# Kernel optimization log

Hardware: AMD Instinct MI355X
Metric: run time of the kernel (lower is better)

Reference implementation:

```python
"""Hybrid bidirectional encoder trunk (Griffin-style gated parallel merge of two token mixers).

One layer:
  u = RMSNorm_pre(x)
  proj = u @ w_in   (single combined projection; columns partitioned into
                     [attn q | attn k | attn v | rwkv slice | branch gates])
  A: banded windowed GQA (|t-s| <= 128) with ALiBi penalty and a learned per-head sink logit
  B: bidirectional RWKV-7 time mixing (one scan per direction, separate decay / in-context-rate params)
  merged = sigmoid(gate_A) * (A @ Wa) + sigmoid(gate_B) * (B @ Wb)
  x = x + RMSNorm_post(merged @ w_out)
  x = x + RMSNorm_post_ffn(ConvGLU(RMSNorm_pre_ffn(x)))   (centred depthwise conv, width 3)

Inputs:  x_prompt (BATCH, SEQ, D_MODEL), x_sample (DEC_BATCH, DEC_SEQ, D_MODEL), weights with leading DEPTH axis.
Outputs: (y_prompt (BATCH, SEQ, D_MODEL), y_sample (DEC_BATCH, DEC_SEQ, D_MODEL)).
"""
import math
import jax, jax.numpy as jnp
from jax import lax

D_MODEL = 1024
BATCH = 1
SEQ = 16384
DEPTH = 1
DEC_BATCH = 32
DEC_SEQ = 2048

ATT_H = 8
ATT_KV = 2
ATT_G = ATT_H // ATT_KV
ATT_HD = 64
ATT_W = ATT_H * ATT_HD
ATT_KV_W = ATT_KV * ATT_HD
WINDOW = 128
BLK = 128
ATT_SCALE = 1.0 / math.sqrt(ATT_HD)
RW_H = 8
RW_N = 64
RW_W = RW_H * RW_N
DECAY_LORA = 64
AAA_LORA = 64
GATE_LORA = 160
RW_MIX_W = 3 * RW_W + 2 * DECAY_LORA + 2 * AAA_LORA + GATE_LORA
GATE_W = 2 * D_MODEL
IN_W = ATT_W + 2 * ATT_KV_W + RW_MIX_W + GATE_W
D_FF = 2816
NORM_EPS = 1e-6
GN_EPS = 64e-5


def rms_norm(x, g):
    xf = x.astype(jnp.float32)
    y = xf * lax.rsqrt(jnp.mean(xf * xf, axis=-1, keepdims=True) + NORM_EPS)
    return (y * g.astype(jnp.float32)).astype(x.dtype)


def banded_gqa_alibi_sink(q, k, v, sink):
    B, T = q.shape[0], q.shape[1]
    nb = T // BLK
    kp = jnp.pad(k, ((0, 0), (BLK, BLK), (0, 0), (0, 0)))
    vp = jnp.pad(v, ((0, 0), (BLK, BLK), (0, 0), (0, 0)))
    slopes = jnp.exp2(-8.0 / ATT_H * jnp.arange(1, ATT_H + 1, dtype=jnp.float32)).reshape(ATT_KV, ATT_G)
    offs_q = jnp.arange(BLK)
    offs_k = jnp.arange(3 * BLK) - BLK
    dist = jnp.abs(offs_q[:, None] - offs_k[None, :])
    penalty = slopes[:, :, None, None] * dist.astype(jnp.float32)
    sink_b = sink.astype(jnp.float32).reshape(ATT_KV, ATT_G)[None, :, :, None, None]

    def block(i):
        start = i * BLK
        qb = lax.dynamic_slice_in_dim(q, start, BLK, axis=1)
        kb = lax.dynamic_slice_in_dim(kp, start, 3 * BLK, axis=1)
        vb = lax.dynamic_slice_in_dim(vp, start, 3 * BLK, axis=1)
        kpos = start - BLK + offs_k
        valid = (dist <= WINDOW) & ((kpos >= 0) & (kpos < T))[None, :]
        s = jnp.einsum('bqkgd,bskd->bkgqs', qb, kb).astype(jnp.float32) * ATT_SCALE - penalty
        s = jnp.where(valid, s, -jnp.inf)
        mx = jnp.maximum(jnp.max(s, axis=-1, keepdims=True), sink_b)
        p = jnp.exp(s - mx)
        den = jnp.sum(p, axis=-1, keepdims=True) + jnp.exp(sink_b - mx)
        return jnp.einsum('bkgqs,bskd->bqkgd', (p / den).astype(vb.dtype), vb)

    o = lax.map(block, jnp.arange(nb))
    return jnp.moveaxis(o, 0, 1).reshape(B, T, ATT_W)


def _heads(t):
    return t.reshape(t.shape[:-1] + (RW_H, RW_N))


def _scan_shared(t):
    tt = jnp.moveaxis(t, 1, 0)
    return jnp.stack([tt, tt[::-1]], axis=1)


def _scan_dir(t):
    tt = jnp.transpose(t, (1, 2, 0, 3, 4))
    return jnp.stack([tt[:, 0], tt[::-1, 1]], axis=1)


def _rwkv_step(S, inp):
    r, w, k, v, aa, bb = inp
    sa = jnp.einsum('dbhij,dbhj->dbhi', S, aa)
    S = S * w[..., None, :] + sa[..., :, None] * bb[..., None, :] + v[..., :, None] * k[..., None, :]
    y = jnp.einsum('dbhij,dbhj->dbhi', S, r)
    return S, y


def rwkv7_bidir(z, mu_prev, mu_next, w0, w2, a0, a2, g2, k_k, k_a, r_k, ln_w, ln_b):
    B, T, _ = z.shape
    z = z.astype(jnp.float32)
    zp = jnp.pad(z, ((0, 0), (1, 1), (0, 0)))
    z = z + mu_prev * (zp[:, :-2] - z) + mu_next * (zp[:, 2:] - z)
    o1 = RW_W; o2 = 2 * RW_W; o3 = 3 * RW_W
    o4 = o3 + 2 * DECAY_LORA; o5 = o4 + 2 * AAA_LORA
    r, k, v, wd, ad, gd = jnp.split(z, [o1, o2, o3, o4, o5], axis=-1)
    wd = wd.reshape(B, T, 2, DECAY_LORA)
    ad = ad.reshape(B, T, 2, AAA_LORA)
    w_log = -jax.nn.softplus(-(w0 + jnp.einsum('btdl,dlc->btdc', jnp.tanh(wd), w2))) - 0.5
    decay = jnp.exp(-jnp.exp(w_log))
    a = jax.nn.sigmoid(a0 + jnp.einsum('btdl,dlc->btdc', ad, a2))
    g = jnp.matmul(jax.nn.sigmoid(gd), g2)
    kk = _heads(k * k_k)
    kk = kk / jnp.maximum(jnp.sqrt(jnp.sum(kk * kk, axis=-1, keepdims=True)), 1e-12)
    k_dir = k[:, :, None, :] * (1.0 + (a - 1.0) * k_a)
    r_h, v_h = _heads(r), _heads(v)
    k_dir_h, decay_h, a_h = _heads(k_dir), _heads(decay), _heads(a)
    xs = (_scan_shared(r_h), _scan_dir(decay_h), _scan_dir(k_dir_h), _scan_shared(v_h),
          _scan_shared(-kk), _scan_dir(kk[:, :, None] * a_h))
    S0 = jnp.zeros((2, B, RW_H, RW_N, RW_N), jnp.float32)
    _, ys = lax.scan(_rwkv_step, S0, xs)
    y = jnp.moveaxis(ys[:, 0] + ys[::-1, 1], 0, 1)
    mu = jnp.mean(y, axis=-1, keepdims=True)
    var = jnp.mean(jnp.square(y - mu), axis=-1, keepdims=True)
    y = (y - mu) * lax.rsqrt(var + GN_EPS) * _heads(ln_w) + _heads(ln_b)
    bonus = jnp.sum(jnp.sum(r_h[:, :, None] * k_dir_h * r_k, axis=-1, keepdims=True), axis=2) * v_h
    return (y + bonus).reshape(B, T, RW_W) * g


def conv_glu_ffn(u, w_up, conv_w, conv_b, w_down):
    h = u @ w_up
    hp = jnp.pad(h, ((0, 0), (1, 1), (0, 0)))
    h = hp[:, :-2] * conv_w[0] + hp[:, 1:-1] * conv_w[1] + hp[:, 2:] * conv_w[2] + conv_b
    gate, up = jnp.split(h, 2, axis=-1)
    return (jax.nn.gelu(gate, approximate=True) * up) @ w_down


def encoder_layer(x, g_mix_pre, g_mix_post, g_ffn_pre, g_ffn_post, w_in, attn_sink,
                  rw_mu_prev, rw_mu_next, rw_w0, rw_w2, rw_a0, rw_a2, rw_g2, rw_k_k, rw_k_a,
                  rw_r_k, rw_ln_w, rw_ln_b, w_branch_attn, w_branch_rwkv, w_out,
                  w_ffn_up, ffn_conv_w, ffn_conv_b, w_ffn_down):
    B, T, _ = x.shape
    u = rms_norm(x, g_mix_pre)
    proj = u @ w_in
    c1 = ATT_W; c2 = c1 + ATT_KV_W; c3 = c2 + ATT_KV_W; c4 = c3 + RW_MIX_W
    q, k, v, z, gates = jnp.split(proj, [c1, c2, c3, c4], axis=-1)
    q = q.reshape(B, T, ATT_KV, ATT_G, ATT_HD)
    k = k.reshape(B, T, ATT_KV, ATT_HD)
    v = v.reshape(B, T, ATT_KV, ATT_HD)
    o_attn = banded_gqa_alibi_sink(q, k, v, attn_sink)
    o_rwkv = rwkv7_bidir(z, rw_mu_prev, rw_mu_next, rw_w0, rw_w2, rw_a0, rw_a2, rw_g2,
                         rw_k_k, rw_k_a, rw_r_k, rw_ln_w, rw_ln_b).astype(x.dtype)
    g_attn, g_rwkv = jnp.split(jax.nn.sigmoid(gates), 2, axis=-1)
    merged = g_attn * (o_attn @ w_branch_attn) + g_rwkv * (o_rwkv @ w_branch_rwkv)
    h = x + rms_norm(merged @ w_out, g_mix_post)
    f = conv_glu_ffn(rms_norm(h, g_ffn_pre), w_ffn_up, ffn_conv_w, ffn_conv_b, w_ffn_down)
    return h + rms_norm(f, g_ffn_post)


def setup_inputs(seed: int = 0) -> dict:
    key = jax.random.key(seed)
    ks = jax.random.split(key, 32)
    L = DEPTH
    f32 = jnp.float32

    def nrm(k, shape, scale):
        return jax.random.normal(k, shape, f32) * scale

    def unif(k, shape, lo, hi):
        return jax.random.uniform(k, shape, f32, minval=lo, maxval=hi)

    return {
        "x_prompt": nrm(ks[0], (BATCH, SEQ, D_MODEL), 1.0),
        "x_sample": nrm(ks[1], (DEC_BATCH, DEC_SEQ, D_MODEL), 1.0),
        "norm_mix_pre": 1.0 + nrm(ks[2], (L, D_MODEL), 0.02),
        "norm_mix_post": 1.0 + nrm(ks[3], (L, D_MODEL), 0.02),
        "norm_ffn_pre": 1.0 + nrm(ks[4], (L, D_MODEL), 0.02),
        "norm_ffn_post": 1.0 + nrm(ks[5], (L, D_MODEL), 0.02),
        "w_in": nrm(ks[6], (L, D_MODEL, IN_W), D_MODEL ** -0.5),
        "attn_sink": nrm(ks[7], (L, ATT_H), 0.5),
        "rw_mu_prev": unif(ks[8], (L, RW_MIX_W), 0.0, 0.5),
        "rw_mu_next": unif(ks[9], (L, RW_MIX_W), 0.0, 0.5),
        "rw_w0": unif(ks[10], (L, 2, RW_W), -5.0, -0.5),
        "rw_w2": nrm(ks[11], (L, 2, DECAY_LORA, RW_W), 0.1),
        "rw_a0": nrm(ks[12], (L, 2, RW_W), 0.1),
        "rw_a2": nrm(ks[13], (L, 2, AAA_LORA, RW_W), 0.5 * AAA_LORA ** -0.5),
        "rw_g2": nrm(ks[14], (L, GATE_LORA, RW_W), GATE_LORA ** -0.5),
        "rw_k_k": 0.85 + nrm(ks[15], (L, RW_W), 0.02),
        "rw_k_a": 1.0 + nrm(ks[16], (L, RW_W), 0.02),
        "rw_r_k": nrm(ks[17], (L, RW_H, RW_N), 0.1),
        "rw_ln_w": 1.0 + nrm(ks[18], (L, RW_W), 0.02),
        "rw_ln_b": nrm(ks[19], (L, RW_W), 0.02),
        "w_branch_attn": nrm(ks[20], (L, ATT_W, D_MODEL), ATT_W ** -0.5),
        "w_branch_rwkv": nrm(ks[21], (L, RW_W, D_MODEL), RW_W ** -0.5),
        "w_out": nrm(ks[22], (L, D_MODEL, D_MODEL), D_MODEL ** -0.5),
        "w_ffn_up": nrm(ks[23], (L, D_MODEL, 2 * D_FF), D_MODEL ** -0.5),
        "ffn_conv_w": nrm(ks[24], (L, 3, 2 * D_FF), 3.0 ** -0.5),
        "ffn_conv_b": nrm(ks[25], (L, 2 * D_FF), 0.02),
        "w_ffn_down": nrm(ks[26], (L, D_FF, D_MODEL), D_FF ** -0.5),
    }


def reference(x_prompt, x_sample, norm_mix_pre, norm_mix_post, norm_ffn_pre, norm_ffn_post,
              w_in, attn_sink, rw_mu_prev, rw_mu_next, rw_w0, rw_w2, rw_a0, rw_a2, rw_g2,
              rw_k_k, rw_k_a, rw_r_k, rw_ln_w, rw_ln_b, w_branch_attn, w_branch_rwkv, w_out,
              w_ffn_up, ffn_conv_w, ffn_conv_b, w_ffn_down):
    def run(x):
        h = x
        for l in range(DEPTH):
            h = encoder_layer(h, norm_mix_pre[l], norm_mix_post[l], norm_ffn_pre[l], norm_ffn_post[l],
                              w_in[l], attn_sink[l], rw_mu_prev[l], rw_mu_next[l], rw_w0[l], rw_w2[l],
                              rw_a0[l], rw_a2[l], rw_g2[l], rw_k_k[l], rw_k_a[l], rw_r_k[l],
                              rw_ln_w[l], rw_ln_b[l], w_branch_attn[l], w_branch_rwkv[l], w_out[l],
                              w_ffn_up[l], ffn_conv_w[l], ffn_conv_b[l], w_ffn_down[l])
        return h

    y_prompt = run(x_prompt)
    y_sample = run(x_sample)
    return (y_prompt, y_sample)
```

## Files before the change

kernel.hip:

```cpp
#include <hip/hip_runtime.h>
#include <hip/hip_cooperative_groups.h>
#include <cstdint>
#include <cstdio>
namespace cg = cooperative_groups;

#ifndef NAIVE_GEMM
#define NAIVE_GEMM 0
#endif
#ifndef NAIVE_TR
#define NAIVE_TR 0
#endif
#ifndef DUP_MASK
#define DUP_MASK 0
#endif
#ifndef COOP_MODE
#define COOP_MODE 1
#endif

typedef unsigned short bf16_t;
typedef short bf16x8 __attribute__((ext_vector_type(8)));
typedef short s16x4 __attribute__((ext_vector_type(4)));
typedef float f32x4 __attribute__((ext_vector_type(4)));
typedef float f32x2 __attribute__((ext_vector_type(2)));
typedef unsigned u32x4 __attribute__((ext_vector_type(4)));
typedef unsigned u32x2 __attribute__((ext_vector_type(2)));
typedef __bf16 bf16x2_t __attribute__((ext_vector_type(2)));
#define DI __device__ __forceinline__

constexpr int M_TOK = 81920, DM = 1024, T_P = 16384, T_S = 2048;
constexpr int IN_W = 4768, RWW = 512, DFF = 2816, ZW = 1952, ZLD = 2048, LINW = 416, QKVW = 768, SGW = 2048;
constexpr int HALF_ROWS = 40960;
constexpr int NTHR = 512, NWV = NTHR / 64;
constexpr size_t MBY = 1ull << 20;
constexpr size_t OFF_WZT = 0, OFF_WQGT = 4 * MBY, OFF_WAT = OFF_WQGT + 2816ull * 1024 * 2, OFF_WBT = OFF_WAT + MBY, OFF_WOT = OFF_WBT + MBY,
                 OFF_WUPT = OFF_WOT + 2 * MBY, OFF_WDNT = OFF_WUPT + 11 * MBY, OFF_W2T = 30 * MBY, OFF_A2T = OFF_W2T + 128 * 1024,
                 OFF_G2T = OFF_A2T + 128 * 1024;
constexpr size_t OFF_RSTDX = 32 * MBY, OFF_RSTDH = 33 * MBY;
constexpr size_t OFF_XB = 34 * MBY;
constexpr size_t OFF_R = 194 * MBY, OFF_V = 274 * MBY, OFF_NKK = 354 * MBY, OFF_BF = 434 * MBY  ;
constexpr size_t OFF_KSH = 594 * MBY, OFF_LIN = 674 * MBY, OFF_G = 739 * MBY, OFF_YS = 819 * MBY  ;
constexpr size_t OFF_ORW = OFF_KSH;
constexpr size_t OFF_QKV = 194 * MBY, OFF_OATT = 314 * MBY, OFF_MERGED = 394 * MBY, OFF_SG = 674 * MBY  ;
constexpr size_t OFF_MO = OFF_XB, OFF_HB = 194 * MBY, OFF_HUP = 354 * MBY  , OFF_ACT = 794 * MBY  , OFF_ACT1 = 34 * MBY  , OFF_F = 354 * MBY  ;
constexpr size_t SEG = (size_t)M_TOK * 512 * 2;

struct Params { const float* in[27]; float* out; unsigned char* ws; };

DI unsigned pk2(float lo, float hi) { f32x2 v = {lo, hi}; bf16x2_t b = __builtin_convertvector(v, bf16x2_t); return __builtin_bit_cast(unsigned, b); }
DI float lo2f(unsigned u) { return __uint_as_float(u << 16); }
DI float hi2f(unsigned u) { return __uint_as_float(u & 0xffff0000u); }
DI float bf2f(bf16_t v) { return __uint_as_float(((unsigned)v) << 16); }
DI void unpack8(const u32x4 u, float* f) { f[0] = lo2f(u.x); f[1] = hi2f(u.x); f[2] = lo2f(u.y); f[3] = hi2f(u.y); f[4] = lo2f(u.z); f[5] = hi2f(u.z); f[6] = lo2f(u.w); f[7] = hi2f(u.w); }
DI u32x4 pack8(const float* f) { u32x4 u; u.x = pk2(f[0], f[1]); u.y = pk2(f[2], f[3]); u.z = pk2(f[4], f[5]); u.w = pk2(f[6], f[7]); return u; }
DI float sigmoidf_(float x) { return 1.f / (1.f + __expf(-x)); }
DI float wave_sum(float v) {
#pragma unroll
  for (int o = 32; o >= 1; o >>= 1) v += __shfl_xor(v, o);
  return v;
}
DI void seq_of(int row, int& start, int& T) { if (row < T_P) { start = 0; T = T_P; } else { start = T_P + ((row - T_P) / T_S) * T_S; T = T_S; } }

DI void transpose_job(const float* __restrict__ src, int srcN, int K, int n0, int ncols, int ncols_pad, bf16_t* __restrict__ dst,
                              const float* __restrict__ scale, float* lds) {
  const int ntn = (ncols_pad + 63) / 64, ntk = (K + 63) / 64, tid = threadIdx.x;
  if (NAIVE_TR) {
    for (size_t idx = (size_t)blockIdx.x * NTHR + tid; idx < (size_t)ncols_pad * K; idx += (size_t)gridDim.x * NTHR) {
      const int n = (int)(idx / K), k = (int)(idx % K);
      float v = 0.f;
      if (n < ncols) { v = src[(size_t)k * srcN + n0 + n]; if (scale) v *= scale[k]; }
      dst[idx] = (bf16_t)(pk2(v, 0.f) & 0xffffu);
    }
    return;
  }
  for (int t = blockIdx.x; t < ntn * ntk; t += gridDim.x) {
    const int tk = t % ntk, tn = t / ntk;
// ... 115 lines not shown
#define NAIVE_GEMM 0
#endif
#ifndef NAIVE_TR
#define NAIVE_TR 0
#endif
template <int MT, int NT, class Epi>
DI void gemm_tile_naive(const bf16_t* A, int lda, const bf16_t* Bt, int ldb, int K, int row0, int col0, Epi& epi) {
  const int tid = threadIdx.x, lane = tid & 63, wid = tid >> 6, wm = wid >> 1, wn = wid & 1, fr = lane & 15, fq = lane >> 4;
  for (int i = 0; i < MT; ++i)
    for (int j = 0; j < NT; ++j) {
      const int row = row0 + wm * MT * 16 + i * 16 + fr, col = col0 + wn * NT * 16 + j * 16 + fq * 4;
      f32x4 acc = {0.f, 0.f, 0.f, 0.f};
      for (int k = 0; k < K; k += 8) {
        float a[8]; unpack8(*(const u32x4*)(A + (size_t)row * lda + k), a);
#pragma unroll
        for (int jj = 0; jj < 4; ++jj) { float b[8]; unpack8(*(const u32x4*)(Bt + (size_t)(col + jj) * ldb + k), b);
#pragma unroll
          for (int e = 0; e < 8; ++e) acc[jj] += a[e] * b[e]; }
      }
      epi(row, col, acc);
    }
}
DI void store4(bf16_t* ptr, f32x4 v) { u32x2 o; o.x = pk2(v.x, v.y); o.y = pk2(v.z, v.w); *(u32x2*)ptr = o; }
DI f32x4 load4(const bf16_t* ptr) { const u32x2 u = *(const u32x2*)ptr; return (f32x4){lo2f(u.x), hi2f(u.x), lo2f(u.y), hi2f(u.y)}; }

constexpr int GMT = 8, GNT = 4, GBM = 32 * GMT, GBN = 32 * GNT;

struct EpiScaleStore { bf16_t* O; int ldo; const float* rstd; int rowoff;
  DI void operator()(int row, int col, f32x4 v) { const float s = rstd[row]; store4(O + (size_t)(row - rowoff) * ldo + col, v * s); } };
struct EpiQG { bf16_t* qkv; bf16_t* sg; const float* rstd;
  DI void operator()(int row, int col, f32x4 v) { const float s = rstd[row]; v = v * s;
    if (col < QKVW) store4(qkv + (size_t)row * QKVW + col, v);
    else { f32x4 g = {sigmoidf_(v.x), sigmoidf_(v.y), sigmoidf_(v.z), sigmoidf_(v.w)}; store4(sg + (size_t)row * SGW + (col - QKVW), g); } } };
struct EpiW { bf16_t* O; const float* w0;
  DI void operator()(int row, int col, f32x4 v) { f32x4 o;
#pragma unroll
    for (int j = 0; j < 4; ++j) { const float x = w0[col + j] + v[j]; const float sp = fmaxf(-x, 0.f) + __logf(1.f + __expf(-fabsf(x)));
      const float e = __expf(-sp - 0.5f); o[j] = 1.f - __expf(-e); }
    store4(O + (size_t)row * RWW + col, o); } };
struct EpiA { bf16_t* KO; bf16_t* BO; const bf16_t* ksh; const bf16_t* nkk; const float* a0; const float* k_a;
  DI void operator()(int row, int col, f32x4 v) { const f32x4 k = load4(ksh + (size_t)row * RWW + col), nk = load4(nkk + (size_t)row * RWW + col); f32x4 ko, bo;
#pragma unroll
    for (int j = 0; j < 4; ++j) { const float a = sigmoidf_(a0[col + j] + v[j]); ko[j] = k[j] * (1.f + (a - 1.f) * k_a[col + j]); bo[j] = -nk[j] * a; }
    store4(KO + (size_t)row * RWW + col, ko); store4(BO + (size_t)row * RWW + col, bo); } };
struct EpiStore { bf16_t* O; int ldo;
  DI void operator()(int row, int col, f32x4 v) { store4(O + (size_t)row * ldo + col, v); } };
struct EpiMerge1 { bf16_t* O; const bf16_t* sg;
  DI void operator()(int row, int col, f32x4 v) { const f32x4 g = load4(sg + (size_t)row * SGW + col); store4(O + (size_t)row * DM + col, v * g); } };
struct EpiMerge2 { bf16_t* O; const bf16_t* sg;
  DI void operator()(int row, int col, f32x4 v) { const f32x4 g = load4(sg + (size_t)row * SGW + 1024 + col); bf16_t* o = O + (size_t)row * DM + col; const f32x4 prev = load4(o); store4(o, prev + v * g); } };

constexpr int LROW8 = 144, T8 = 256, STAGE8 = 2 * T8 * LROW8;
template <class Epi>
DI void gemm_tile8(const bf16_t* __restrict__ A, int lda, const bf16_t* __restrict__ Bt, int ldb, int K, int row0, int col0,
                   unsigned char* lds, Epi& epi) {
  const int tid = threadIdx.x, lane = tid & 63, wid = tid >> 6, wm = wid >> 2, wn = wid & 3, fr = lane & 15, fq = lane >> 4;
  f32x4 acc[8][4];
#pragma unroll
  for (int i = 0; i < 8; ++i)
#pragma unroll
    for (int j = 0; j < 4; ++j) acc[i][j] = (f32x4){0.f, 0.f, 0.f, 0.f};
  u32x4 ra[4], rb[4];
  const int lrow = tid >> 3, lkc = tid & 7;
  const bf16_t* ap = A + (size_t)(row0 + lrow) * lda + lkc * 8;
  const bf16_t* bp = Bt + (size_t)(col0 + lrow) * ldb + lkc * 8;
  const size_t astep = (size_t)64 * lda, bstep = (size_t)64 * ldb;
  unsigned char* wa = lds + lrow * LROW8 + lkc * 16;
  const int nk = K / 64, krem = K & 63;
#pragma unroll
  for (int i = 0; i < 4; ++i) ra[i] = *(const u32x4*)(ap + i * astep);
#pragma unroll
  for (int i = 0; i < 4; ++i) rb[i] = *(const u32x4*)(bp + i * bstep);
#pragma unroll
  for (int i = 0; i < 4; ++i) *(u32x4*)(wa + i * 64 * LROW8) = ra[i];
#pragma unroll
  for (int i = 0; i < 4; ++i) *(u32x4*)(wa + T8 * LROW8 + i * 64 * LROW8) = rb[i];
  __syncthreads();
  const int nkt = nk + (krem ? 1 : 0);
  for (int kt = 0; kt < nkt; ++kt) {
    const bool more = kt + 1 < nkt;
    const unsigned char* sa = lds + (kt & 1) * STAGE8 + (wm * 128 + fr) * LROW8 + fq * 16;
    const unsigned char* sb = lds + (kt & 1) * STAGE8 + T8 * LROW8 + (wn * 64 + fr) * LROW8 + fq * 16;
    const int nsub = (kt == nk) ? 1 : 2;
#pragma unroll
    for (int ks = 0; ks < 2; ++ks) {
      if (ks < nsub) {
        bf16x8 bfv[4];
#pragma unroll
        for (int j = 0; j < 4; ++j) bfv[j] = *(const bf16x8*)(sb + j * 16 * LROW8 + ks * 64);
#pragma unroll
        for (int ih = 0; ih < 2; ++ih) {
          bf16x8 af[4];
#pragma unroll
          for (int i = 0; i < 4; ++i) af[i] = *(const bf16x8*)(sa + (ih * 4 + i) * 16 * LROW8 + ks * 64);
#pragma unroll
          for (int i = 0; i < 4; ++i) {
#pragma unroll
            for (int j = 0; j < 4; ++j) acc[ih * 4 + i][j] = __builtin_amdgcn_mfma_f32_16x16x32_bf16(bfv[j], af[i], acc[ih * 4 + i][j], 0, 0, 0);
            if (ks == 0 && i == 1) {
              asm volatile("" ::: "memory");
              if (more) {
                const int koff = (kt + 1) * 64 - ((kt + 1 == nk && krem && lkc >= 4) ? 32 : 0);
                if (ih == 0) {
#pragma unroll
                  for (int q = 0; q < 4; ++q) ra[q] = *(const u32x4*)(ap + q * astep + koff);
                } else {
#pragma unroll
                  for (int q = 0; q < 4; ++q) rb[q] = *(const u32x4*)(bp + q * bstep + koff);
                }
              }
              asm volatile("" ::: "memory");
            }
          }
        }
      }
    }
    if (more) {
      unsigned char* da = wa + ((kt + 1) & 1) * STAGE8;
#pragma unroll
      for (int i = 0; i < 4; ++i) *(u32x4*)(da + i * 64 * LROW8) = ra[i];
#pragma unroll
      for (int i = 0; i < 4; ++i) *(u32x4*)(da + T8 * LROW8 + i * 64 * LROW8) = rb[i];
    }
    __syncthreads();
  }
#pragma unroll
  for (int i = 0; i < 8; ++i)
#pragma unroll
    for (int j = 0; j < 4; ++j) epi(row0 + wm * 128 + i * 16 + fr, col0 + wn * 64 + j * 16 + fq * 4, acc[i][j]);
}

DI void tile_of(int t, int ntm, int ntn, int& tm, int& tn) {
  const int G = gridDim.x;
  if ((G & 7) == 0 && (ntm & 31) == 0) {
    const int x = t & 7, l = (t >> 3), mper = ntm >> 3;
    const int gs = (mper & 7) == 0 ? 8 : 4;
    const int grp = l / (gs * ntn), r = l % (gs * ntn);
    tm = x * mper + grp * gs + (r % gs); tn = r / gs;
  } else { tm = t / ntn; tn = t % ntn; }
}
template <int MT = 0, class Epi>
DI void gemm_phase(const bf16_t* A, int lda, const bf16_t* Bt, int ldb, int K, int rows0, int nrows, int N, unsigned char* lds, Epi& epi, int rot = 0) {
  const int ntn = N / T8, ntm = nrows / T8;
  for (int t = (int)((blockIdx.x + rot) % gridDim.x); t < ntn * ntm; t += gridDim.x) {
    int tm, tn; tile_of(t, ntm, ntn, tm, tn);
// ... 205 lines not shown
#pragma unroll
        for (int j = 0; j < 4; ++j) acc[j] += *(const f32x4*)(P + m * 64 + fj + j * 4) * s;
      }
#pragma unroll
      for (int j = 0; j < 4; ++j) { nxt[fi * 65 + fj + j * 4] = acc[j].x; nxt[fi * 65 + fj + j * 4 + 1] = acc[j].y; nxt[fi * 65 + fj + j * 4 + 2] = acc[j].z; nxt[fi * 65 + fj + j * 4 + 3] = acc[j].w; }
      }
      __syncthreads();
      float* t2 = cur; cur = nxt; nxt = t2;
    }
    float S[64];
#pragma unroll
    for (int j = 0; j < 64; ++j) S[j] = cur[lane * 65 + j];
    const bf16_t* QB = (const bf16_t*)(ws + OFF_QB + (size_t)d * T_P * RWW * 2);
    bf16_t* YS = (bf16_t*)(ws + OFF_YS + (size_t)d * SEG);
#pragma unroll 1
    for (int i = c * CHL + sub * SUBL + wid; i < c * CHL + (sub + 1) * SUBL; i += NWV) {
      const int t = d ? T_P - 1 - i : i; const size_t o = (size_t)t * RWW + h * 64;
      float corr = 0.f;
#pragma unroll
      for (int c8 = 0; c8 < 8; ++c8) { float q[8]; unpack8(*(const u32x4*)(QB + o + c8 * 8), q);
#pragma unroll
        for (int e = 0; e < 8; ++e) corr += S[c8 * 8 + e] * q[e]; }
      const float y = bf2f(YS[o + lane]) + corr;
      YS[o + lane] = (bf16_t)(pk2(y, 0.f) & 0xffffu);
    }
  }
}

DI void phase_rwfinish(const Params& p) {
  unsigned char* ws = p.ws;
  const bf16_t* YF = (const bf16_t*)(ws + OFF_YS); const bf16_t* YB = (const bf16_t*)(ws + OFF_YS + SEG);
  const bf16_t* R = (const bf16_t*)(ws + OFF_R); const bf16_t* V = (const bf16_t*)(ws + OFF_V); const bf16_t* G = (const bf16_t*)(ws + OFF_G);
  const bf16_t* KF = (const bf16_t*)((const unsigned char*)p.out + 2 * SEG); const bf16_t* KB = (const bf16_t*)((const unsigned char*)p.out + 3 * SEG);
  bf16_t* O = (bf16_t*)(ws + OFF_ORW);
  const float* r_k = p.in[17]; const float* ln_w = p.in[18]; const float* ln_b = p.in[19];
  const int lane = threadIdx.x & 63, gw = blockIdx.x * NWV + (threadIdx.x >> 6), nw = gridDim.x * NWV;
  for (int it = gw; it < M_TOK * 2; it += nw) {
    const int row = it >> 1, ch = (it & 1) * 256 + lane * 4;
    const size_t o = (size_t)row * RWW + ch;
    const f32x4 yf = load4(YF + o), yb = load4(YB + o), r = load4(R + o), kf = load4(KF + o), kb = load4(KB + o), v = load4(V + o), g = load4(G + o);
    const f32x4 y = yf + yb;
    const f32x4 rk = *(const f32x4*)(r_k + ch);
    float s = y.x + y.y + y.z + y.w;
    const f32x4 bq = r * (kf + kb) * rk;
    float bs = bq.x + bq.y + bq.z + bq.w;
#pragma unroll
    for (int m = 1; m < 16; m <<= 1) { s += __shfl_xor(s, m); bs += __shfl_xor(bs, m); }
    const float mu = s * (1.f / 64.f);
    const f32x4 dv = y - mu;
    float q = dv.x * dv.x + dv.y * dv.y + dv.z * dv.z + dv.w * dv.w;
#pragma unroll
    for (int m = 1; m < 16; m <<= 1) q += __shfl_xor(q, m);
    const float rs = rsqrtf(q * (1.f / 64.f) + 64e-5f);
    const f32x4 lw = *(const f32x4*)(ln_w + ch), lb = *(const f32x4*)(ln_b + ch);
    const f32x4 res = (dv * rs * lw + lb + v * bs) * g;
    store4(O + o, res);
  }
}

DI void phase_attn(const Params& p, unsigned char* lds) {
  unsigned char* ws = p.ws;
  const bf16_t* qkv = (const bf16_t*)(ws + OFF_QKV);
  bf16_t* oatt = (bf16_t*)(ws + OFF_OATT);
  const int tid = threadIdx.x, lane = tid & 63, wid = tid >> 6, fr = lane & 15, fq = lane >> 4;
  const int kvh = wid >> 2;
  bf16_t* KsAll = (bf16_t*)lds; bf16_t* VtAll = (bf16_t*)(lds + 9216);
  const bf16_t* Ks = KsAll + kvh * (32 * 72);
  const bf16_t* Vt = VtAll + kvh * (64 * 36);
  const int njobs = M_TOK / 32;
  for (int job = blockIdx.x; job < njobs; job += gridDim.x) {
    const int q0 = job * 32;
    int start, T; seq_of(q0, start, T);
    const int h = wid;
    const float slope = exp2f(-(float)(h + 1)), sink = p.in[7][h];
    bf16x8 qf[2][2];
#pragma unroll
    for (int mt = 0; mt < 2; ++mt)
#pragma unroll
      for (int ks = 0; ks < 2; ++ks) qf[mt][ks] = *(const bf16x8*)(qkv + (size_t)(q0 + mt * 16 + fr) * QKVW + h * 64 + ks * 32 + fq * 8);
    f32x4 o[4][2];
#pragma unroll
    for (int a = 0; a < 4; ++a)
#pragma unroll
      for (int b = 0; b < 2; ++b) o[a][b] = (f32x4){0.f, 0.f, 0.f, 0.f};
    float mrun[2], lrun[2];
#pragma unroll
    for (int mt = 0; mt < 2; ++mt) { mrun[mt] = sink; lrun[mt] = fq == 0 ? 1.f : 0.f; }
#pragma unroll 1
    for (int kt = 0; kt < 9; ++kt) {
      const int kb = q0 - 128 + kt * 32, kbr = kb - start;
      if (kbr < 128 || kbr >= T + 128) continue;
      const bool phantom = kbr >= T;
      __syncthreads();
      {
        const int skv = tid >> 8, key = (tid & 255) >> 3, dc = tid & 7;
        const bf16_t* src = qkv + (size_t)(kb + key) * QKVW + 512 + skv * 64 + dc * 8;
// ... 25 lines not shown
#pragma unroll
          for (int j = 0; j < 4; ++j) {
            const int tk = kb + nt * 16 + fq * 4 + j; const int dist = tq > tk ? tq - tk : tk - tq;
            const float sc = dist <= 128 ? s[nt][j] * 0.125f - slope * (float)dist : -1e30f;
            s[nt][j] = sc; mx = fmaxf(mx, sc);
          }
        mx = fmaxf(mx, __shfl_xor(mx, 16)); mx = fmaxf(mx, __shfl_xor(mx, 32));
        const float mnew = fmaxf(mrun[mt], mx), alpha = __expf(mrun[mt] - mnew);
        mrun[mt] = mnew;
        float ls = 0.f;
#pragma unroll
        for (int nt = 0; nt < 2; ++nt)
#pragma unroll
          for (int j = 0; j < 4; ++j) { const float pe = __expf(s[nt][j] - mnew); s[nt][j] = pe; ls += pe; }
        lrun[mt] = lrun[mt] * alpha + ls;
#pragma unroll
        for (int dt = 0; dt < 4; ++dt) o[dt][mt] = o[dt][mt] * alpha;
        u32x4 pu; pu.x = pk2(s[0][0], s[0][1]); pu.y = pk2(s[0][2], s[0][3]); pu.z = pk2(s[1][0], s[1][1]); pu.w = pk2(s[1][2], s[1][3]);
        const bf16x8 pf = __builtin_bit_cast(bf16x8, pu);
#pragma unroll
        for (int dt = 0; dt < 4; ++dt) {
          const bf16_t* vrow = Vt + (dt * 16 + fr) * 36 + fq * 4;
          u32x4 vu; const u32x2 v0 = *(const u32x2*)(vrow), v1 = *(const u32x2*)(vrow + 16);
          vu.x = v0.x; vu.y = v0.y; vu.z = v1.x; vu.w = v1.y;
          o[dt][mt] = __builtin_amdgcn_mfma_f32_16x16x32_bf16(__builtin_bit_cast(bf16x8, vu), pf, o[dt][mt], 0, 0, 0);
        }
      }
    }
#pragma unroll
    for (int mt = 0; mt < 2; ++mt) {
      float l = lrun[mt]; l += __shfl_xor(l, 16); l += __shfl_xor(l, 32);
      const float inv = 1.f / l;
#pragma unroll
      for (int dt = 0; dt < 4; ++dt) store4(oatt + (size_t)(q0 + mt * 16 + fr) * 512 + h * 64 + dt * 16 + fq * 4, o[dt][mt] * inv);
    }
  }
}


#ifndef NAIVE_ATTN
#define NAIVE_ATTN 0
#endif
#ifndef NAIVE_SCAN
#define NAIVE_SCAN 0
#endif
DI void phase_attn_naive(const Params& p) {
  unsigned char* ws = p.ws;
  const bf16_t* qkv = (const bf16_t*)(ws + OFF_QKV);
  bf16_t* oatt = (bf16_t*)(ws + OFF_OATT);
  const int lane = threadIdx.x & 63, gw = blockIdx.x * NWV + (threadIdx.x >> 6), nw = gridDim.x * NWV;
  for (int item = gw; item < M_TOK * 8; item += nw) {
    const int row = item >> 3, h = item & 7, kvh = h >> 2;
    int start, T; seq_of(row, start, T);
    const float slope = exp2f(-(float)(h + 1)), sink = p.in[7][h];
    const float q = bf2f(qkv[(size_t)row * QKVW + h * 64 + lane]);
    const int lo = max(row - 128, start + 128), hi = min(row + 128, start + T + 127);
    float m = sink, l = 1.f, acc = 0.f;
    for (int s = lo; s <= hi; ++s) {
      const bool real = s < start + T;
      const float kx = real ? bf2f(qkv[(size_t)s * QKVW + 512 + kvh * 64 + lane]) : 0.f;
      const float vx = real ? bf2f(qkv[(size_t)s * QKVW + 640 + kvh * 64 + lane]) : 0.f;
      const int dist = row > s ? row - s : s - row;
      const float sc = wave_sum(q * kx) * 0.125f - slope * (float)dist;
      const float mnew = fmaxf(m, sc), alpha = __expf(m - mnew), pe = __expf(sc - mnew);
      l = l * alpha + pe; acc = acc * alpha + pe * vx; m = mnew;
    }
    oatt[(size_t)row * 512 + h * 64 + lane] = (bf16_t)(pk2(acc / l, 0.f) & 0xffffu);
  }
}
DI void phase_scan_naive(const Params& p) {
  unsigned char* ws = p.ws;
  const bf16_t* R = (const bf16_t*)(ws + OFF_R); const bf16_t* V = (const bf16_t*)(ws + OFF_V); const bf16_t* NKK = (const bf16_t*)(ws + OFF_NKK);
  const int wid = threadIdx.x >> 6, lane = threadIdx.x & 63;
  for (int chain = wid * gridDim.x + blockIdx.x; chain < 33 * 16; chain += 4 * gridDim.x) {
    const int seq = chain >> 4, hd = chain & 15, h = hd >> 1, d = hd & 1;
    const int start = seq == 0 ? 0 : T_P + (seq - 1) * T_S, T = seq == 0 ? T_P : T_S;
    const bf16_t* Wd = (const bf16_t*)((const unsigned char*)p.out + (size_t)d * SEG);
    const bf16_t* Kd = (const bf16_t*)((const unsigned char*)p.out + (size_t)(2 + d) * SEG);
    const bf16_t* Bd = (const bf16_t*)(ws + OFF_BF + (size_t)d * SEG);
    bf16_t* YS = (bf16_t*)(ws + OFF_YS + (size_t)d * SEG);
    float S[64];
#pragma unroll
    for (int j = 0; j < 64; ++j) S[j] = 0.f;
    for (int i = 0; i < T; ++i) {
      const int t = d ? T - 1 - i : i; const size_t o = (size_t)(start + t) * RWW + h * 64;
      const float v = bf2f(V[o + lane]);
      float sa = 0.f;
#pragma unroll
      for (int c = 0; c < 8; ++c) { float a[8]; unpack8(*(const u32x4*)(NKK + o + c * 8), a);
#pragma unroll
        for (int e = 0; e < 8; ++e) sa += S[c * 8 + e] * a[e]; }
      float y = 0.f;
#pragma unroll
      for (int c = 0; c < 8; ++c) { float w[8], k[8], b[8], r[8];
        unpack8(*(const u32x4*)(Wd + o + c * 8), w); unpack8(*(const u32x4*)(Kd + o + c * 8), k); unpack8(*(const u32x4*)(Bd + o + c * 8), b); unpack8(*(const u32x4*)(R + o + c * 8), r);
#pragma unroll
        for (int e = 0; e < 8; ++e) { const float sn = S[c * 8 + e] * (1.f - w[e]) + sa * b[e] + v * k[e]; S[c * 8 + e] = sn; y += sn * r[e]; } }
      YS[o + lane] = (bf16_t)(pk2(y, 0.f) & 0xffffu);
    }
  }
// ... 103 lines not shown
      }
      *(u32x4*)(ACT + (size_t)(lr0 + r) * DFF + c) = pack8(o);
#pragma unroll
      for (int part = 0; part < 2; ++part)
#pragma unroll
        for (int e = 0; e < 8; ++e) { prev[part][e] = cur[part][e]; cur[part][e] = nxt[part][e]; }
    }
  }
}

constexpr int NPHASE = 18;
constexpr int LDS_BYTES = 2 * STAGE8;
static_assert(LDS_BYTES >= 2 * 64 * 65 * 4 && LDS_BYTES >= 9216 + 64 * 68 * 2, "lds");

template <int PH>
DI void run_phase(const Params& p, unsigned char* lds) {
  unsigned char* ws = p.ws;
  if constexpr (PH == 0) phase_prep(p, lds);
  else if constexpr (PH == 1) { EpiScaleStore e{(bf16_t*)p.out, ZLD, (const float*)(ws + OFF_RSTDX), 0};
    gemm_phase((const bf16_t*)(ws + OFF_XB), DM, (const bf16_t*)(ws + OFF_WZT), DM, DM, 0, M_TOK, ZLD, lds, e); }
  else if constexpr (PH == 2) phase_rwprep(p);
  else if constexpr (PH == 3) {
#pragma unroll 1
    for (int d = 0; d < 2; ++d) {
      EpiW ew{(bf16_t*)((unsigned char*)p.out + (size_t)d * SEG), p.in[10] + d * 512};
      gemm_phase((const bf16_t*)(ws + OFF_LIN) + d * 64, LINW, (const bf16_t*)(ws + OFF_W2T) + d * 512 * 64, 64, 64, 0, M_TOK, RWW, lds, ew, d * 128);
      EpiA ea{(bf16_t*)((unsigned char*)p.out + (size_t)(2 + d) * SEG), (bf16_t*)(ws + OFF_BF + (size_t)d * SEG), (const bf16_t*)(ws + OFF_KSH),
              (const bf16_t*)(ws + OFF_NKK), p.in[12] + d * 512, p.in[16]};
      gemm_phase((const bf16_t*)(ws + OFF_LIN) + 128 + d * 64, LINW, (const bf16_t*)(ws + OFF_A2T) + d * 512 * 64, 64, 64, 0, M_TOK, RWW, lds, ea, 128 - d * 128);
    }
    EpiStore eg{(bf16_t*)(ws + OFF_G), RWW};
    gemm_phase((const bf16_t*)(ws + OFF_LIN) + 256, LINW, (const bf16_t*)(ws + OFF_G2T), 160, 160, 0, M_TOK, RWW, lds, eg);
  }
  else if constexpr (PH == 4) phase_scan(p, lds);
  else if constexpr (PH == 5) phase_scan_fix(p, lds);
  else if constexpr (PH == 6) phase_rwfinish(p);
  else if constexpr (PH == 7) { EpiQG e{(bf16_t*)(ws + OFF_QKV), (bf16_t*)(ws + OFF_SG), (const float*)(ws + OFF_RSTDX)};
    gemm_phase((const bf16_t*)(ws + OFF_XB), DM, (const bf16_t*)(ws + OFF_WQGT), DM, DM, 0, M_TOK, 2816, lds, e); }
  else if constexpr (PH == 8) { if (NAIVE_ATTN) phase_attn_naive(p); else phase_attn(p, lds); }
  else if constexpr (PH == 9) {
    EpiMerge1 e1{(bf16_t*)(ws + OFF_MERGED), (const bf16_t*)(ws + OFF_SG)};
    EpiMerge2 e2{(bf16_t*)(ws + OFF_MERGED), (const bf16_t*)(ws + OFF_SG)};
    const int ntn = DM / T8, ntm = M_TOK / T8;
    for (int t = blockIdx.x; t < ntn * ntm; t += gridDim.x) {
      int tm, tn; tile_of(t, ntm, ntn, tm, tn);
      gemm_tile8((const bf16_t*)(ws + OFF_OATT), 512, (const bf16_t*)(ws + OFF_WAT), 512, 512, tm * T8, tn * T8, lds, e1);
    }
    asm volatile("" ::: "memory");
    for (int t = blockIdx.x; t < ntn * ntm; t += gridDim.x) {
      int tm, tn; tile_of(t, ntm, ntn, tm, tn);
      gemm_tile8((const bf16_t*)(ws + OFF_ORW), 512, (const bf16_t*)(ws + OFF_WBT), 512, 512, tm * T8, tn * T8, lds, e2);
    }
  }
  else if constexpr (PH == 10) { EpiStore e{(bf16_t*)(ws + OFF_MO), DM};
    gemm_phase((const bf16_t*)(ws + OFF_MERGED), DM, (const bf16_t*)(ws + OFF_WOT), DM, DM, 0, M_TOK, DM, lds, e); }
  else if constexpr (PH == 11) phase_row_h(p);
  else if constexpr (PH == 12 || PH == 14) { constexpr int hf = PH == 12 ? 0 : 1;
    EpiScaleStore e{(bf16_t*)(ws + OFF_HUP), 2 * DFF, (const float*)(ws + OFF_RSTDH), hf * HALF_ROWS};
    gemm_phase((const bf16_t*)(ws + OFF_HB), DM, (const bf16_t*)(ws + OFF_WUPT), DM, DM, hf * HALF_ROWS, HALF_ROWS, 2 * DFF, lds, e); }
  else if constexpr (PH == 13 || PH == 15) phase_convglu(p, PH == 13 ? 0 : 1);
  else if constexpr (PH == 16) {
    EpiStore e{(bf16_t*)(ws + OFF_F), DM};
    const bf16_t* A0 = (const bf16_t*)(ws + OFF_ACT);
    const bf16_t* A1 = (const bf16_t*)(ws + OFF_ACT1) - (size_t)HALF_ROWS * DFF;
    const int ntn = DM / T8, ntm = M_TOK / T8;
    for (int t = blockIdx.x; t < ntn * ntm; t += gridDim.x) {
      int tm, tn; tile_of(t, ntm, ntn, tm, tn);
      gemm_tile8(tm * T8 < HALF_ROWS ? A0 : A1, DFF, (const bf16_t*)(ws + OFF_WDNT), DFF, DFF, tm * T8, tn * T8, lds, e);
    }
  }
  else if constexpr (PH == 17) phase_row_out(p);
}

constexpr size_t OFF_BAR = 1016 * MBY;
DI void grid_barrier(const Params& p, int k) {
  __syncthreads();
  if (threadIdx.x == 0) {
    unsigned* base = (unsigned*)(p.ws + OFF_BAR);
    const int g = blockIdx.x & 7, G = gridDim.x, ng = (G - g + 7) >> 3;
    const unsigned ngroups = G < 8 ? G : 8;
    __builtin_amdgcn_fence(__ATOMIC_RELEASE, "agent");
    const unsigned old = __hip_atomic_fetch_add(base + g * 64, 1u, __ATOMIC_RELAXED, __HIP_MEMORY_SCOPE_AGENT);
    if (old + 1 == (unsigned)(k * ng)) __hip_atomic_fetch_add(base + 8 * 64, 1u, __ATOMIC_RELAXED, __HIP_MEMORY_SCOPE_AGENT);
    while (__hip_atomic_load(base + 8 * 64, __ATOMIC_RELAXED, __HIP_MEMORY_SCOPE_AGENT) < (unsigned)k * ngroups) __builtin_amdgcn_s_sleep(1);
// ... 59 lines not shown
```

Before: 7.075 ms.

## Co-schedule attention with RWKV scan in one phase and split gate GEMM

Restructures the phase schedule so the QKV projection runs first, then the RWKV scan (3 waves per block) and a new per-wave banded attention kernel (5 waves per block) run concurrently in a single phase. The gate projection is split into its own GEMM phase, and buffers are remapped so attention output overwrites the q slice of the QKV buffer and the RWKV output goes into the output buffer. The GEMM inner loop also moves its global prefetch to after all four MFMA rows instead of mid-loop. The aim is to hide the latency-bound scan behind attention compute and to reduce workspace traffic. The cost is a risk of load imbalance between the two co-scheduled halves and reduced attention tile reuse at wave granularity.

```diff
diff --git a/kernel.hip b/kernel.hip
--- a/kernel.hip
+++ b/kernel.hip
@@ -39,8 +39,7 @@
 constexpr size_t OFF_XB = 34 * MBY;
 constexpr size_t OFF_R = 194 * MBY, OFF_V = 274 * MBY, OFF_NKK = 354 * MBY, OFF_BF = 434 * MBY  ;
 constexpr size_t OFF_KSH = 594 * MBY, OFF_LIN = 674 * MBY, OFF_G = 739 * MBY, OFF_YS = 819 * MBY  ;
-constexpr size_t OFF_ORW = OFF_KSH;
-constexpr size_t OFF_QKV = 194 * MBY, OFF_OATT = 314 * MBY, OFF_MERGED = 394 * MBY, OFF_SG = 674 * MBY  ;
+constexpr size_t OFF_QKV = 594 * MBY  , OFF_MERGED = 714 * MBY  , OFF_SG = 194 * MBY  ;
 constexpr size_t OFF_MO = OFF_XB, OFF_HB = 194 * MBY, OFF_HUP = 354 * MBY  , OFF_ACT = 794 * MBY  , OFF_ACT1 = 34 * MBY  , OFF_F = 354 * MBY  ;
 constexpr size_t SEG = (size_t)M_TOK * 512 * 2;
 
@@ -222,6 +221,9 @@
   DI void operator()(int row, int col, f32x4 v) { const float s = rstd[row]; v = v * s;
     if (col < QKVW) store4(qkv + (size_t)row * QKVW + col, v);
     else { f32x4 g = {sigmoidf_(v.x), sigmoidf_(v.y), sigmoidf_(v.z), sigmoidf_(v.w)}; store4(sg + (size_t)row * SGW + (col - QKVW), g); } } };
+struct EpiGate { bf16_t* sg; const float* rstd;
+  DI void operator()(int row, int col, f32x4 v) { const float s = rstd[row]; v = v * s;
+    f32x4 g = {sigmoidf_(v.x), sigmoidf_(v.y), sigmoidf_(v.z), sigmoidf_(v.w)}; store4(sg + (size_t)row * SGW + col, g); } };
 struct EpiW { bf16_t* O; const float* w0;
   DI void operator()(int row, int col, f32x4 v) { f32x4 o;
 #pragma unroll
@@ -284,23 +286,22 @@
 #pragma unroll
           for (int i = 0; i < 4; ++i) af[i] = *(const bf16x8*)(sa + (ih * 4 + i) * 16 * LROW8 + ks * 64);
 #pragma unroll
-          for (int i = 0; i < 4; ++i) {
+          for (int i = 0; i < 4; ++i)
 #pragma unroll
             for (int j = 0; j < 4; ++j) acc[ih * 4 + i][j] = __builtin_amdgcn_mfma_f32_16x16x32_bf16(bfv[j], af[i], acc[ih * 4 + i][j], 0, 0, 0);
-            if (ks == 0 && i == 1) {
-              asm volatile("" ::: "memory");
-              if (more) {
-                const int koff = (kt + 1) * 64 - ((kt + 1 == nk && krem && lkc >= 4) ? 32 : 0);
-                if (ih == 0) {
-#pragma unroll
-                  for (int q = 0; q < 4; ++q) ra[q] = *(const u32x4*)(ap + q * astep + koff);
-                } else {
-#pragma unroll
-                  for (int q = 0; q < 4; ++q) rb[q] = *(const u32x4*)(bp + q * bstep + koff);
-                }
+          if (ks == 0) {
+            asm volatile("" ::: "memory");
+            if (more) {
+              const int koff = (kt + 1) * 64 - ((kt + 1 == nk && krem && lkc >= 4) ? 32 : 0);
+              if (ih == 0) {
+#pragma unroll
+                for (int i = 0; i < 4; ++i) ra[i] = *(const u32x4*)(ap + i * astep + koff);
+              } else {
+#pragma unroll
+                for (int i = 0; i < 4; ++i) rb[i] = *(const u32x4*)(bp + i * bstep + koff);
               }
-              asm volatile("" ::: "memory");
             }
+            asm volatile("" ::: "memory");
           }
         }
       }
@@ -572,7 +573,7 @@
   const bf16_t* YF = (const bf16_t*)(ws + OFF_YS); const bf16_t* YB = (const bf16_t*)(ws + OFF_YS + SEG);
   const bf16_t* R = (const bf16_t*)(ws + OFF_R); const bf16_t* V = (const bf16_t*)(ws + OFF_V); const bf16_t* G = (const bf16_t*)(ws + OFF_G);
   const bf16_t* KF = (const bf16_t*)((const unsigned char*)p.out + 2 * SEG); const bf16_t* KB = (const bf16_t*)((const unsigned char*)p.out + 3 * SEG);
-  bf16_t* O = (bf16_t*)(ws + OFF_ORW);
+  bf16_t* O = (bf16_t*)p.out;
   const float* r_k = p.in[17]; const float* ln_w = p.in[18]; const float* ln_b = p.in[19];
   const int lane = threadIdx.x & 63, gw = blockIdx.x * NWV + (threadIdx.x >> 6), nw = gridDim.x * NWV;
   for (int it = gw; it < M_TOK * 2; it += nw) {
@@ -601,7 +602,7 @@
 DI void phase_attn(const Params& p, unsigned char* lds) {
   unsigned char* ws = p.ws;
   const bf16_t* qkv = (const bf16_t*)(ws + OFF_QKV);
-  bf16_t* oatt = (bf16_t*)(ws + OFF_OATT);
+  bf16_t* oatt = (bf16_t*)(ws + OFF_QKV);
   const int tid = threadIdx.x, lane = tid & 63, wid = tid >> 6, fr = lane & 15, fq = lane >> 4;
   const int kvh = wid >> 2;
   bf16_t* KsAll = (bf16_t*)lds; bf16_t* VtAll = (bf16_t*)(lds + 9216);
@@ -693,11 +694,108 @@
       float l = lrun[mt]; l += __shfl_xor(l, 16); l += __shfl_xor(l, 32);
       const float inv = 1.f / l;
 #pragma unroll
-      for (int dt = 0; dt < 4; ++dt) store4(oatt + (size_t)(q0 + mt * 16 + fr) * 512 + h * 64 + dt * 16 + fq * 4, o[dt][mt] * inv);
-    }
-  }
-}
-
+      for (int dt = 0; dt < 4; ++dt) store4(oatt + (size_t)(q0 + mt * 16 + fr) * QKVW + h * 64 + dt * 16 + fq * 4, o[dt][mt] * inv);
+    }
+  }
+}
+
+
+DI void phase_attn_wave(const Params& p, unsigned char* ldsw, int first, int stride) {
+  unsigned char* ws = p.ws;
+  const bf16_t* qkv = (const bf16_t*)(ws + OFF_QKV);
+  bf16_t* oatt = (bf16_t*)(ws + OFF_QKV);
+  const int lane = threadIdx.x & 63, fr = lane & 15, fq = lane >> 4;
+  bf16_t* Ks = (bf16_t*)ldsw;
+  bf16_t* Vt = (bf16_t*)(ldsw + 4608);
+  const int njobs = (M_TOK / 32) * 8;
+  for (int job = first; job < njobs; job += stride) {
+    const int q0 = (job >> 3) * 32, h = job & 7, kvh = h >> 2;
+    int start, T; seq_of(q0, start, T);
+    const float slope = exp2f(-(float)(h + 1)), sink = p.in[7][h];
+    bf16x8 qf[2][2];
+#pragma unroll
+    for (int mt = 0; mt < 2; ++mt)
+#pragma unroll
+      for (int ks = 0; ks < 2; ++ks) qf[mt][ks] = *(const bf16x8*)(qkv + (size_t)(q0 + mt * 16 + fr) * QKVW + h * 64 + ks * 32 + fq * 8);
+    f32x4 o[4][2];
+#pragma unroll
+    for (int a = 0; a < 4; ++a)
+#pragma unroll
+      for (int b = 0; b < 2; ++b) o[a][b] = (f32x4){0.f, 0.f, 0.f, 0.f};
+    float mrun[2], lrun[2];
+#pragma unroll
+    for (int mt = 0; mt < 2; ++mt) { mrun[mt] = sink; lrun[mt] = fq == 0 ? 1.f : 0.f; }
+#pragma unroll 1
+    for (int kt = 0; kt < 9; ++kt) {
+      const int kb = q0 - 128 + kt * 32, kbr = kb - start;
+      if (kbr < 128 || kbr >= T + 128) continue;
+      const bool phantom = kbr >= T;
+      asm volatile("" ::: "memory");
+#pragma unroll
+      for (int i = 0; i < 4; ++i) {
+        const int c = lane + 64 * i, key = c >> 3, dc = c & 7;
+        const bf16_t* src = qkv + (size_t)(kb + key) * QKVW + 512 + kvh * 64 + dc * 8;
+        u32x4 kvv = {0u, 0u, 0u, 0u}, vv = {0u, 0u, 0u, 0u};
+        if (!phantom) { kvv = *(const u32x4*)src; vv = *(const u32x4*)(src + 128); }
+        *(u32x4*)(Ks + key * 72 + dc * 8) = kvv;
+        const unsigned w[4] = {vv.x, vv.y, vv.z, vv.w};
+#pragma unroll
+        for (int e = 0; e < 4; ++e) { Vt[(dc * 8 + 2 * e) * 36 + key] = (bf16_t)(w[e] & 0xffffu); Vt[(dc * 8 + 2 * e + 1) * 36 + key] = (bf16_t)(w[e] >> 16); }
+      }
+      asm volatile("s_waitcnt lgkmcnt(0)" ::: "memory");
+#pragma unroll
+      for (int mt = 0; mt < 2; ++mt) {
+        f32x4 s[2];
+#pragma unroll
+        for (int nt = 0; nt < 2; ++nt) {
+          s[nt] = (f32x4){0.f, 0.f, 0.f, 0.f};
+#pragma unroll
+          for (int ks = 0; ks < 2; ++ks) {
+            const bf16x8 kf = *(const bf16x8*)(Ks + (nt * 16 + fr) * 72 + ks * 32 + fq * 8);
+            s[nt] = __builtin_amdgcn_mfma_f32_16x16x32_bf16(kf, qf[mt][ks], s[nt], 0, 0, 0);
+          }
+        }
+        const int tq = q0 + mt * 16 + fr;
+        float mx = -1e30f;
+#pragma unroll
+        for (int nt = 0; nt < 2; ++nt)
+#pragma unroll
+          for (int j = 0; j < 4; ++j) {
+            const int tk = kb + nt * 16 + fq * 4 + j; const int dist = tq > tk ? tq - tk : tk - tq;
+            const float sc = dist <= 128 ? s[nt][j] * 0.125f - slope * (float)dist : -1e30f;
+            s[nt][j] = sc; mx = fmaxf(mx, sc);
+          }
+        mx = fmaxf(mx, __shfl_xor(mx, 16)); mx = fmaxf(mx, __shfl_xor(mx, 32));
+        const float mnew = fmaxf(mrun[mt], mx), alpha = __expf(mrun[mt] - mnew);
+        mrun[mt] = mnew;
+        float ls = 0.f;
+#pragma unroll
+        for (int nt = 0; nt < 2; ++nt)
+#pragma unroll
+          for (int j = 0; j < 4; ++j) { const float pe = __expf(s[nt][j] - mnew); s[nt][j] = pe; ls += pe; }
+        lrun[mt] = lrun[mt] * alpha + ls;
+#pragma unroll
+        for (int dt = 0; dt < 4; ++dt) o[dt][mt] = o[dt][mt] * alpha;
+        u32x4 pu; pu.x = pk2(s[0][0], s[0][1]); pu.y = pk2(s[0][2], s[0][3]); pu.z = pk2(s[1][0], s[1][1]); pu.w = pk2(s[1][2], s[1][3]);
+        const bf16x8 pf = __builtin_bit_cast(bf16x8, pu);
+#pragma unroll
+        for (int dt = 0; dt < 4; ++dt) {
+          const bf16_t* vrow = Vt + (dt * 16 + fr) * 36 + fq * 4;
+          u32x4 vu; const u32x2 v0 = *(const u32x2*)(vrow), v1 = *(const u32x2*)(vrow + 16);
+          vu.x = v0.x; vu.y = v0.y; vu.z = v1.x; vu.w = v1.y;
+          o[dt][mt] = __builtin_amdgcn_mfma_f32_16x16x32_bf16(__builtin_bit_cast(bf16x8, vu), pf, o[dt][mt], 0, 0, 0);
+        }
+      }
+    }
+#pragma unroll
+    for (int mt = 0; mt < 2; ++mt) {
+      float l = lrun[mt]; l += __shfl_xor(l, 16); l += __shfl_xor(l, 32);
+      const float inv = 1.f / l;
+#pragma unroll
+      for (int dt = 0; dt < 4; ++dt) store4(oatt + (size_t)(q0 + mt * 16 + fr) * QKVW + h * 64 + dt * 16 + fq * 4, o[dt][mt] * inv);
+    }
+  }
+}
 
 #ifndef NAIVE_ATTN
 #define NAIVE_ATTN 0
@@ -708,7 +806,7 @@
 DI void phase_attn_naive(const Params& p) {
   unsigned char* ws = p.ws;
   const bf16_t* qkv = (const bf16_t*)(ws + OFF_QKV);
-  bf16_t* oatt = (bf16_t*)(ws + OFF_OATT);
+  bf16_t* oatt = (bf16_t*)(ws + OFF_QKV);
   const int lane = threadIdx.x & 63, gw = blockIdx.x * NWV + (threadIdx.x >> 6), nw = gridDim.x * NWV;
   for (int item = gw; item < M_TOK * 8; item += nw) {
     const int row = item >> 3, h = item & 7, kvh = h >> 2;
@@ -726,7 +824,7 @@
       const float mnew = fmaxf(m, sc), alpha = __expf(m - mnew), pe = __expf(sc - mnew);
       l = l * alpha + pe; acc = acc * alpha + pe * vx; m = mnew;
     }
-    oatt[(size_t)row * 512 + h * 64 + lane] = (bf16_t)(pk2(acc / l, 0.f) & 0xffffu);
+    oatt[(size_t)row * QKVW + h * 64 + lane] = (bf16_t)(pk2(acc / l, 0.f) & 0xffffu);
   }
 }
 DI void phase_scan_naive(const Params& p) {
@@ -896,24 +994,29 @@
     EpiStore eg{(bf16_t*)(ws + OFF_G), RWW};
     gemm_phase((const bf16_t*)(ws + OFF_LIN) + 256, LINW, (const bf16_t*)(ws + OFF_G2T), 160, 160, 0, M_TOK, RWW, lds, eg);
   }
-  else if constexpr (PH == 4) phase_scan(p, lds);
-  else if constexpr (PH == 5) phase_scan_fix(p, lds);
-  else if constexpr (PH == 6) phase_rwfinish(p);
-  else if constexpr (PH == 7) { EpiQG e{(bf16_t*)(ws + OFF_QKV), (bf16_t*)(ws + OFF_SG), (const float*)(ws + OFF_RSTDX)};
-    gemm_phase((const bf16_t*)(ws + OFF_XB), DM, (const bf16_t*)(ws + OFF_WQGT), DM, DM, 0, M_TOK, 2816, lds, e); }
-  else if constexpr (PH == 8) { if (NAIVE_ATTN) phase_attn_naive(p); else phase_attn(p, lds); }
+  else if constexpr (PH == 4) { EpiQG e{(bf16_t*)(ws + OFF_QKV), nullptr, (const float*)(ws + OFF_RSTDX)};
+    gemm_phase((const bf16_t*)(ws + OFF_XB), DM, (const bf16_t*)(ws + OFF_WQGT), DM, DM, 0, M_TOK, QKVW, lds, e); }
+  else if constexpr (PH == 5) {
+    const int wid = threadIdx.x >> 6;
+    if (wid < 3) phase_scan(p, lds);
+    else phase_attn_wave(p, lds + 3 * SCAN_WLDS + (wid - 3) * 9216, (int)blockIdx.x * 5 + (wid - 3), (int)gridDim.x * 5);
+  }
+  else if constexpr (PH == 6) phase_scan_fix(p, lds);
+  else if constexpr (PH == 7) phase_rwfinish(p);
+  else if constexpr (PH == 8) { EpiGate e{(bf16_t*)(ws + OFF_SG), (const float*)(ws + OFF_RSTDX)};
+    gemm_phase((const bf16_t*)(ws + OFF_XB), DM, (const bf16_t*)(ws + OFF_WQGT) + (size_t)QKVW * DM, DM, DM, 0, M_TOK, SGW, lds, e); }
   else if constexpr (PH == 9) {
     EpiMerge1 e1{(bf16_t*)(ws + OFF_MERGED), (const bf16_t*)(ws + OFF_SG)};
     EpiMerge2 e2{(bf16_t*)(ws + OFF_MERGED), (const bf16_t*)(ws + OFF_SG)};
     const int ntn = DM / T8, ntm = M_TOK / T8;
     for (int t = blockIdx.x; t < ntn * ntm; t += gridDim.x) {
       int tm, tn; tile_of(t, ntm, ntn, tm, tn);
-      gemm_tile8((const bf16_t*)(ws + OFF_OATT), 512, (const bf16_t*)(ws + OFF_WAT), 512, 512, tm * T8, tn * T8, lds, e1);
+      gemm_tile8((const bf16_t*)(ws + OFF_QKV), QKVW, (const bf16_t*)(ws + OFF_WAT), 512, 512, tm * T8, tn * T8, lds, e1);
     }
     asm volatile("" ::: "memory");
     for (int t = blockIdx.x; t < ntn * ntm; t += gridDim.x) {
       int tm, tn; tile_of(t, ntm, ntn, tm, tn);
-      gemm_tile8((const bf16_t*)(ws + OFF_ORW), 512, (const bf16_t*)(ws + OFF_WBT), 512, 512, tm * T8, tn * T8, lds, e2);
+      gemm_tile8((const bf16_t*)p.out, 512, (const bf16_t*)(ws + OFF_WBT), 512, 512, tm * T8, tn * T8, lds, e2);
     }
   }
   else if constexpr (PH == 10) { EpiStore e{(bf16_t*)(ws + OFF_MO), DM};
```

Measured after the change: 7.057 ms. About the same (-0.3%).
